# Performance work log

Hardware: AMD Instinct MI355X
Metric: run time of the kernel (lower is better)

The kernel has to match this reference:

```python
import math
import jax, jax.numpy as jnp
from jax import lax

D_MODEL = 1024
BATCH = 2
SEQ = 16384
DEPTH = 4

N_META = 16
CHUNK = 64
CONV_K = 4
N_BRANCH = 4
BRANCH_W = D_MODEL // 2

GDN_DK = 128
GDN_DV = 128
GDN_HEADS = BRANCH_W // GDN_DV

M2_HEADDIM = 64
M2_HEADS = BRANCH_W // M2_HEADDIM
M2_GROUPS = 2
M2_HPG = M2_HEADS // M2_GROUPS
M2_DSTATE = 128

HG_DK = 128
HG_HEADS = BRANCH_W // HG_DK
HG_DV = BRANCH_W // HG_HEADS

S5_GROUP = 16
S5_NG = BRANCH_W // S5_GROUP
S5_P = 64

ALPHA = (2 * DEPTH) ** 0.25
BETA_INIT = (8 * DEPTH) ** -0.25
LN_EPS = 1e-5
RMS_EPS = 1e-6

IN_SIZES = (
    3 * BRANCH_W,
    BRANCH_W,
    GDN_HEADS,
    GDN_HEADS,
    BRANCH_W + 2 * M2_GROUPS * M2_DSTATE,
    BRANCH_W,
    M2_HEADS,
    BRANCH_W,
    BRANCH_W,
    BRANCH_W,
    BRANCH_W,
    BRANCH_W,
    BRANCH_W,
    N_BRANCH * D_MODEL,
)
N_IN = sum(IN_SIZES)
IN_OFFSETS = tuple(sum(IN_SIZES[:i + 1]) for i in range(len(IN_SIZES) - 1))


def layer_norm(x, g, b):
    xf = x.astype(jnp.float32)
    mu = jnp.mean(xf, axis=-1, keepdims=True)
    var = jnp.mean(jnp.square(xf - mu), axis=-1, keepdims=True)
    return ((xf - mu) * lax.rsqrt(var + LN_EPS) * g + b).astype(x.dtype)


def rms_norm(t):
    return t * lax.rsqrt(jnp.mean(jnp.square(t), axis=-1, keepdims=True) + RMS_EPS)


def l2_norm(t):
    return t * lax.rsqrt(jnp.sum(jnp.square(t), axis=-1, keepdims=True) + RMS_EPS)


def heads(t, n):
    return t.reshape(t.shape[:-1] + (n, t.shape[-1] // n))


def causal_conv(x, w):
    L = x.shape[1]
    xp = jnp.pad(x, ((0, 0), (CONV_K - 1, 0), (0, 0)))
    out = xp[:, CONV_K - 1:] * w[CONV_K - 1]
    for j in range(CONV_K - 1):
        out = out + xp[:, j:j + L] * w[j]
    return out


def front_pad_chunks(t, pad):
    t = jnp.pad(t, ((0, 0), (pad, 0)) + ((0, 0),) * (t.ndim - 2))
    return t.reshape((t.shape[0], -1, CHUNK) + t.shape[2:])


def causal_mask(strict=False):
    i = jnp.arange(CHUNK)
    return (i[:, None] > i[None, :]) if strict else (i[:, None] >= i[None, :])


def gated_delta_rule(q, k, v, g, beta):
    L = q.shape[1]
    pad = (-L) % CHUNK
    prep = lambda t: jnp.moveaxis(front_pad_chunks(t, pad), 3, 1)
    q, k, v, g, beta = prep(q), prep(k), prep(v), prep(g), prep(beta)
    gc = jnp.cumsum(g, axis=-1)
    decay = jnp.exp(jnp.where(causal_mask(), gc[..., :, None] - gc[..., None, :], -jnp.inf))
    kb = k * beta[..., None]
    a = jnp.where(causal_mask(True), jnp.einsum('bhnid,bhnjd->bhnij', kb, k) * decay, 0.0)
    system = a + jnp.eye(CHUNK, dtype=a.dtype)
    u = lax.linalg.triangular_solve(system, v * beta[..., None], left_side=True, lower=True, unit_diagonal=True)
    w = lax.linalg.triangular_solve(system, kb * jnp.exp(gc)[..., None], left_side=True, lower=True, unit_diagonal=True)
    qk = jnp.einsum('bhnid,bhnjd->bhnij', q, k) * decay
    q_dec = q * jnp.exp(gc)[..., None]
    k_dec = k * jnp.exp(gc[..., -1:] - gc)[..., None]
    g_tot = jnp.exp(gc[..., -1])

    def step(S, inp):
        u_n, w_n, qk_n, qd_n, kd_n, gt_n = inp
        v_new = u_n - jnp.einsum('bhck,bhkv->bhcv', w_n, S)
        o_n = jnp.einsum('bhck,bhkv->bhcv', qd_n, S) + jnp.einsum('bhij,bhjv->bhiv', qk_n, v_new)
        S = S * gt_n[..., None, None] + jnp.einsum('bhck,bhcv->bhkv', kd_n, v_new)
        return S, o_n

    xs = tuple(jnp.moveaxis(t, 2, 0) for t in (u, w, qk, q_dec, k_dec, g_tot))
    S0 = jnp.zeros(q.shape[:2] + (q.shape[-1], v.shape[-1]), jnp.float32)
    _, o = lax.scan(step, S0, xs)
    o = jnp.moveaxis(o, 0, 2)
    o = jnp.moveaxis(o, 1, 3).reshape(o.shape[0], -1, o.shape[1], o.shape[-1])
    return o[:, pad:]


def ssd_chunked(xdt, a, Bm, Cm):
    L = xdt.shape[1]
    pad = (-L) % CHUNK
    X = front_pad_chunks(xdt, pad)
    Bsz, Nc = X.shape[:2]
    X = X.reshape(Bsz, Nc, CHUNK, M2_GROUPS, M2_HPG, M2_HEADDIM)
    Bc = front_pad_chunks(Bm, pad)
    Cc = front_pad_chunks(Cm, pad)
    a_cum = jnp.cumsum(front_pad_chunks(a, pad).reshape(Bsz, Nc, CHUNK, M2_GROUPS, M2_HPG), axis=2)
    diff = a_cum[:, :, :, None] - a_cum[:, :, None, :]
    Lmat = jnp.exp(jnp.where(causal_mask()[:, :, None, None], diff, -jnp.inf))
    CB = jnp.einsum('bnlgs,bnmgs->bnlmg', Cc, Bc)
    y_diag = jnp.einsum('bnlmgk,bnmgkp->bnlgkp', CB[..., None] * Lmat, X)
    decay_states = jnp.exp(a_cum[:, :, -1:] - a_cum)
    states = jnp.einsum('bnlgs,bnlgkp->bngkps', Bc, X * decay_states[..., None])
    chunk_decay = jnp.exp(a_cum[:, :, -1])

    def step(S, inp):
        st, dc = inp
        return S * dc[..., None, None] + st, S

    S0 = jnp.zeros((Bsz, M2_GROUPS, M2_HPG, M2_HEADDIM, M2_DSTATE), jnp.float32)
    _, S_start = lax.scan(step, S0, (jnp.moveaxis(states, 1, 0), jnp.moveaxis(chunk_decay, 1, 0)))
    S_start = jnp.moveaxis(S_start, 0, 1)
    y_off = jnp.einsum('bnlgs,bngkps->bnlgkp', Cc, S_start) * jnp.exp(a_cum)[..., None]
    y = (y_diag + y_off).reshape(Bsz, Nc * CHUNK, M2_HEADS, M2_HEADDIM)
    return y[:, pad:]


def hgrn2_chunked(q, log_f, k, i):
    L = q.shape[1]
    pad = (-L) % CHUNK
    prep = lambda t: jnp.moveaxis(front_pad_chunks(t, pad), 3, 1)
    q, log_f, k, i = prep(q), prep(log_f), prep(k), prep(i)
    Bsz, H, Nc = q.shape[:3]

    def intra(S, inp):
        q_t, f_t, k_t, i_t = inp
        S = S * f_t[..., None] + k_t[..., None] * i_t[..., None, :]
        return S, jnp.einsum('bhnk,bhnkv->bhnv', q_t, S)

    xs = tuple(jnp.moveaxis(t, 3, 0) for t in (q, jnp.exp(log_f), k, i))
    S_loc, o_intra = lax.scan(intra, jnp.zeros((Bsz, H, Nc, HG_DK, HG_DV), jnp.float32), xs)
    o_intra = jnp.moveaxis(o_intra, 0, 3)
    g_cum = jnp.cumsum(log_f, axis=3)
    chunk_decay = jnp.exp(g_cum[:, :, :, -1])

    def inter(S, inp):
        s_loc, dc = inp
        return S * dc[..., None] + s_loc, S

    _, S_start = lax.scan(inter, jnp.zeros((Bsz, H, HG_DK, HG_DV), jnp.float32),
                          (jnp.moveaxis(S_loc, 2, 0), jnp.moveaxis(chunk_decay, 2, 0)))
    S_start = jnp.moveaxis(S_start, 0, 2)
    o = o_intra + jnp.einsum('bhnck,bhnkv->bhncv', q * jnp.exp(g_cum), S_start)
    o = jnp.moveaxis(o, 1, 3).reshape(Bsz, Nc * CHUNK, H, HG_DV)
    return o[:, pad:]


def s5_ssm(u, A_re, A_im, B_re, B_im, C_re, C_im, D, log_dt):
    f = lambda t: t.astype(jnp.float32)
    A_re, A_im, B_re, B_im, C_re, C_im, D = map(f, (A_re, A_im, B_re, B_im, C_re, C_im, D))
    Bsz, L, _ = u.shape
    ug = u.reshape(Bsz, L, S5_NG, S5_GROUP)
    dt = jnp.exp(f(log_dt))[:, None]
    mag = jnp.exp(A_re * dt)
    lam_re, lam_im = mag * jnp.cos(A_im * dt), mag * jnp.sin(A_im * dt)
    den = jnp.square(A_re) + jnp.square(A_im)
    nr, ni = lam_re - 1.0, lam_im
    z_re, z_im = (nr * A_re + ni * A_im) / den, (ni * A_re - nr * A_im) / den
    Bb_re = z_re[..., None] * B_re - z_im[..., None] * B_im
    Bb_im = z_re[..., None] * B_im + z_im[..., None] * B_re
    bu_re = jnp.einsum('gpc,blgc->lbgp', Bb_re, ug)
    bu_im = jnp.einsum('gpc,blgc->lbgp', Bb_im, ug)
    a_re = jnp.broadcast_to(lam_re, (L, 1, S5_NG, S5_P))
    a_im = jnp.broadcast_to(lam_im, (L, 1, S5_NG, S5_P))

    def combine(e1, e2):
        a1r, a1i, b1r, b1i = e1
        a2r, a2i, b2r, b2i = e2
        return (a1r * a2r - a1i * a2i, a1r * a2i + a1i * a2r,
                a2r * b1r - a2i * b1i + b2r, a2r * b1i + a2i * b1r + b2i)

    _, _, x_re, x_im = lax.associative_scan(combine, (a_re, a_im, bu_re, bu_im), axis=0)
    y = jnp.einsum('gcp,lbgp->blgc', C_re, x_re) - jnp.einsum('gcp,lbgp->blgc', C_im, x_im)
    return y.reshape(Bsz, L, BRANCH_W) + D * u


def hybrid_layer(h, w_in, gdn_conv_w, gdn_A_log, gdn_dt_bias, gdn_norm_w,
                 m2_conv_w, m2_conv_b, m2_dt_bias, m2_A_log, m2_D, m2_norm_w,
                 hg_lb, hg_norm_w,
                 s5_A_re, s5_A_im, s5_B_re, s5_B_im, s5_C_re, s5_C_im, s5_D, s5_log_dt,
                 s5_glu_w1, s5_glu_w2, w_branch, w_out, ln_g, ln_b):
    f32 = lambda t: t.astype(jnp.float32)
    Bsz, L, _ = h.shape
    proj = h @ w_in
    (gdn_qkv, gdn_z, gdn_b, gdn_a, m2_xbc, m2_z, m2_dt,
     hg_q, hg_f, hg_i, hg_z, s5_u, s5_z, gates) = jnp.split(proj, IN_OFFSETS, axis=-1)

    qkv = jax.nn.silu(causal_conv(f32(gdn_qkv), f32(gdn_conv_w)))
    q, k, v = jnp.split(qkv, 3, axis=-1)
    q = l2_norm(heads(q, GDN_HEADS)) * GDN_DK ** -0.5
    k = l2_norm(heads(k, GDN_HEADS))
    v = heads(v, GDN_HEADS)
    beta = jax.nn.sigmoid(f32(gdn_b))
    g = -jnp.exp(f32(gdn_A_log)) * jax.nn.softplus(f32(gdn_a) + f32(gdn_dt_bias))
    o_a = gated_delta_rule(q, k, v, g, beta)
    y_a = (rms_norm(o_a) * f32(gdn_norm_w)).reshape(Bsz, L, BRANCH_W) * jax.nn.silu(f32(gdn_z))

    xbc = jax.nn.silu(causal_conv(f32(m2_xbc), f32(m2_conv_w)) + f32(m2_conv_b))
    xs, Bm, Cm = jnp.split(xbc, [BRANCH_W, BRANCH_W + M2_GROUPS * M2_DSTATE], axis=-1)
    xs = heads(xs, M2_HEADS)
    Bm, Cm = heads(Bm, M2_GROUPS), heads(Cm, M2_GROUPS)
    dt = jax.nn.softplus(f32(m2_dt) + f32(m2_dt_bias))
# ... rest of the reference not shown
```

## Files before the change

### kernel.hip

```cpp
#include <hip/hip_runtime.h>
#include <hip/hip_cooperative_groups.h>
#include <cstdio>
namespace cg = cooperative_groups;

typedef unsigned short bfu;
using bf16x8 = __attribute__((ext_vector_type(8))) short;
using f32x4 = __attribute__((ext_vector_type(4))) float;
using u16x4 = __attribute__((ext_vector_type(4))) unsigned short;
using u16x8 = __attribute__((ext_vector_type(8))) unsigned short;
#define DI __device__ __forceinline__
#define MFMA16(a, b, c) __builtin_amdgcn_mfma_f32_16x16x32_bf16((a), (b), (c), 0, 0, 0)

#ifndef PH_MASK
#define PH_MASK 0xFFFFFF
#endif
#ifndef MULTI_LAUNCH
#define MULTI_LAUNCH 0
#endif

constexpr int TR = 32896;
constexpr int NCHK = 257;
constexpr int LBATCH = 16448;
constexpr int LDS_BYTES = 73728;
constexpr int NPL = 18;
// ... 379 lines not shown
    bfu* dst = rawQ + which * (64 * 136) + c8;
#pragma unroll
    for (int r = 0; r < 16; ++r) {
      u16x8 o;
#pragma unroll
      for (int c = 0; c < 8; ++c) {
        float v = wt[0][c] * bf2f(xr[r][c]) + wt[1][c] * bf2f(xr[r + 1][c]) + wt[2][c] * bf2f(xr[r + 2][c]) + wt[3][c] * bf2f(xr[r + 3][c]);
        o[c] = f2bf(siluf(v));
      }
      *(u16x8*)(dst + (t0 + r) * 136) = o;
    }
  }
  if (w == 3) {
    const float* ps = Ps + (r0 + lane) * 16;
    float be = sigm(ps[h]);
    float gl = -expf(p.in[6][layer * 4 + h]) * softplusf(ps[4 + h] + p.in[7][layer * 4 + h]);
    float s = wave_scan_incl(gl, lane);
    sm[128 + lane] = be;
    sm[192 + lane] = s;
  }
  __syncthreads();
  if (tid < 128) {
    int row = tid & 63, mat = tid >> 6;
    const bfu* rp = rawQ + mat * (64 * 136) + row * 136;
    float ss = 0.f;
    for (int c = 0; c < 128; ++c) { float v = bf2f(rp[c]); ss += v * v; }
    float sc = rsqrtf(ss + 1e-6f);
    if (mat == 0) sc *= 0.08838834764831845f;
    sm[mat * 64 + row] = sc;
  }
  __syncthreads();
  if (tid < 64) { float be = sm[128 + tid]; sm[256 + tid] = be; sm[320 + tid] = be * sm[64 + tid] * expf(sm[192 + tid]); }
  {
    bf16x8 kf[4], qf[4];
#pragma unroll
    for (int ks = 0; ks < 4; ++ks) {
      kf[ks] = *(const bf16x8*)(rawK + (16 * w + fr) * 136 + ks * 32 + fq * 8);
      qf[ks] = *(const bf16x8*)(rawQ + (16 * w + fr) * 136 + ks * 32 + fq * 8);
    }
    bfu* AMg = Xb + 32768;
    for (int tj = 0; tj < 4; ++tj) {
      if (tj <= w) {
        f32x4 akk = {0.f, 0.f, 0.f, 0.f}, aqk = {0.f, 0.f, 0.f, 0.f};
#pragma unroll
        for (int ks = 0; ks < 4; ++ks) {
          bf16x8 bk = *(const bf16x8*)(rawK + (16 * tj + fr) * 136 + ks * 32 + fq * 8);
          akk = MFMA16(kf[ks], bk, akk);
          aqk = MFMA16(qf[ks], bk, aqk);
        }
        int j = 16 * tj + fr;
        float rkj = sm[64 + j], gcj = sm[192 + j];
#pragma unroll
        for (int r = 0; r < 4; ++r) {
          int i = 16 * w + fq * 4 + r;
          float dec = (i >= j) ? expf(sm[192 + i] - gcj) : 0.f;
          aL[i * 68 + j] = (i > j) ? sm[128 + i] * sm[64 + i] * rkj * akk[r] * dec : 0.f;
          AMg[i * 64 + j] = f2bf((i >= j) ? sm[i] * rkj * aqk[r] * dec : 0.f);
        }
      } else {
#pragma unroll
        for (int r = 0; r < 4; ++r) AMg[(16 * w + fq * 4 + r) * 64 + 16 * tj + fr] = 0;
      }
    }
  }
  __syncthreads();
  {
    const bfu* src = (tid < 128) ? (rawV + tid) : (rawK + (tid - 128));
    const float* rs = sm + ((tid < 128) ? 256 : 320);
    float x[64];
#pragma unroll
// ... 10 lines not shown
        u16x8 o;
#pragma unroll
        for (int j = 0; j < 8; ++j) o[j] = f2bf(x[i + j]);
        *(u16x8*)(UT + i) = o;
      }
    } else {
      bfu* Wg = Xb + 8192 + (tid - 128);
#pragma unroll
      for (int i = 0; i < 64; ++i) Wg[i * 128] = f2bf(x[i]);
    }
  }
  {
    bfu* QDg = Xb;
    bfu* KDTg = Xb + 16384;
    float gl_last = sm[192 + 63];
    for (int idx = tid; idx < 8192; idx += 256) { int i = idx >> 7, c = idx & 127; QDg[idx] = f2bf(bf2f(rawQ[i * 136 + c]) * sm[i] * expf(sm[192 + i])); }
    for (int idx = tid; idx < 8192; idx += 256) { int c = idx >> 6, i = idx & 63; KDTg[idx] = f2bf(bf2f(rawK[i * 136 + c]) * sm[64 + i] * expf(gl_last - sm[192 + i])); }
    if (tid < 128) SC[128 + tid] = expf(gl_last);
  }
  __syncthreads();
}

DI void ssd_prep_item(const Params& p, int layer, int item) {
  const int tid = TIDX, lane = tid & 63, w = tid >> 6, fr = lane & 15, fq = lane >> 4;
  const int g = item & 1, cn = item >> 1, n = cn % NCHK;
  const long r0 = (long)cn * 64;
  const bfu* P = (const bfu*)(p.ws + OFF_P);
  const float* Ps = (const float*)(p.ws + OFF_PS);
  bfu* Xb = (bfu*)(p.ws + OFF_X) + (long)cn * 131072;
  float* SCb = (float*)(p.ws + OFF_SC) + (long)cn * 8 * 256;
  bfu* Bm = (bfu*)g_smem;
  bfu* Cm = Bm + 64 * 136;
  float* cb = (float*)(g_smem + 34816);
  float* sm = (float*)(g_smem + 34816 + 17408);
  {
    int hd = g * 4 + w;
    float dtv = softplusf(Ps[(r0 + lane) * 16 + 8 + hd] + p.in[11][layer * 8 + hd]);
    float a = -dtv * expf(p.in[12][layer * 8 + hd]);
    float ac = wave_scan_incl(a, lane);
    sm[w * 64 + lane] = dtv;
    sm[256 + w * 64 + lane] = ac;
  }
  __syncthreads();
  const float* cw = p.in[9] + layer * 4 * 1024;
  const float* cbias = p.in[10] + layer * 1024;
  copy_z(p, P + r0 * 1536 + 1024 + g * 256, 1536, (bfu*)(p.ws + OFF_Z) + r0 * 512 + g * 256, 32);
  {
    const int cg8 = tid & 63, seg = tid >> 6, t0 = seg * 16;
    const int col = (cg8 < 16) ? 512 + g * 128 + cg8 * 8 : (cg8 < 32) ? 768 + g * 128 + (cg8 - 16) * 8 : g * 256 + (cg8 - 32) * 8;
    u16x8 xr[19];
    const bool nohist = (seg == 0 && n == 0);
#pragma unroll
    for (int i = 0; i < 19; ++i) {
// ... 25 lines not shown
        }
        *(u16x8*)(dst + (t0 + r) * 136) = o;
      }
    } else {
      const int hh = (cg8 - 32) >> 3, pp8 = ((cg8 - 32) & 7) * 8;
      bfu* vtb = Xb + 32768 + (g * 4 + hh) * 12288 + 4096;
      const float alast = sm[256 + hh * 64 + 63];
#pragma unroll
      for (int q4 = 0; q4 < 4; ++q4) {
        float dtv[4], ksv[4];
#pragma unroll
        for (int rr = 0; rr < 4; ++rr) {
          int t = t0 + q4 * 4 + rr;
          const bool padrow = (n == 0 && t < 48);
          dtv[rr] = padrow ? 0.f : sm[hh * 64 + t];
          ksv[rr] = expf(alast - sm[256 + hh * 64 + t]);
        }
#pragma unroll
        for (int c = 0; c < 8; ++c) {
          u16x4 oa, ob;
#pragma unroll
          for (int rr = 0; rr < 4; ++rr) {
            int r = q4 * 4 + rr;
            float v = wt[0][c] * bf2f(xr[r][c]) + wt[1][c] * bf2f(xr[r + 1][c]) + wt[2][c] * bf2f(xr[r + 2][c]) + wt[3][c] * bf2f(xr[r + 3][c]) + bias[c];
            float xd = siluf(v) * dtv[rr];
            oa[rr] = f2bf(xd);
            ob[rr] = f2bf(xd * ksv[rr]);
          }
          *(u16x4*)(vtb + (pp8 + c) * 64 + t0 + q4 * 4) = oa;
          *(u16x4*)(vtb + 4096 + (pp8 + c) * 64 + t0 + q4 * 4) = ob;
        }
// ... 19 lines not shown
    }
    bfu* Cg = Xb + g * 16384;
    bfu* BTg = Cg + 8192;
    for (int idx = tid; idx < 8192; idx += 256) Cg[idx] = Cm[(idx >> 7) * 136 + (idx & 127)];
    for (int idx = tid; idx < 8192; idx += 256) BTg[idx] = Bm[(idx & 63) * 136 + (idx >> 6)];
  }
  __syncthreads();
  for (int hh = 0; hh < 4; ++hh) {
    int hd = g * 4 + hh;
    bfu* AMg = Xb + 32768 + hd * 12288;
    float Dh = p.in[13][layer * 8 + hd];
    const float* dtp = sm + hh * 64;
    const float* acp = sm + 256 + hh * 64;
    for (int idx = tid; idx < 4096; idx += 256) {
      int l = idx >> 6, m = idx & 63;
      float v = (m <= l) ? cb[l * 68 + m] * expf(acp[l] - acp[m]) : 0.f;
      if (m == l) v += Dh / dtp[l];
      AMg[idx] = f2bf(v);
    }
    float* sc = SCb + hd * 256;
    float alast = acp[63];
    if (tid < 64) { sc[tid] = expf(acp[tid]); sc[64 + tid] = expf(alast - acp[tid]); }
    else if (tid < 192) sc[128 + (tid - 64)] = expf(alast);
  }
  __syncthreads();
}

DI void hg_prep_item(const Params& p, int layer, int item) {
  const int tid = TIDX, lane = tid & 63, w = tid >> 6, fr = lane & 15, fq = lane >> 4;
  const int h = item & 3, cn = item >> 2;
  const long r0 = (long)cn * 64;
  const bfu* P = (const bfu*)(p.ws + OFF_P);
  const float* lbv = (const float*)(p.ws + OFF_LB);
  bfu* Xb = (bfu*)(p.ws + OFF_X) + (long)item * 28672;
  float* SC = (float*)(p.ws + OFF_SC) + (long)item * 256;
  bfu* Qall = (bfu*)g_smem;
  bfu* Ks = Qall + 160 * 136;
  float* segs = (float*)(g_smem + 60928);
// ... 14 lines not shown
    }
    float lb[8];
    {
      float4 a4 = *(const float4*)(lbv + h * 128 + k8), b4 = *(const float4*)(lbv + h * 128 + k8 + 4);
      lb[0] = a4.x; lb[1] = a4.y; lb[2] = a4.z; lb[3] = a4.w; lb[4] = b4.x; lb[5] = b4.y; lb[6] = b4.z; lb[7] = b4.w;
    }
    float lf[4][8];
    float ssum[8];
#pragma unroll
    for (int c = 0; c < 8; ++c) ssum[c] = 0.f;
#pragma unroll
    for (int r = 0; r < 4; ++r)
#pragma unroll
      for (int c = 0; c < 8; ++c) {
        float zf = bf2f(fr4[r][c]);
        float f = lb[c] + (1.f - lb[c]) * (1.f / (1.f + expf(-zf)));
        lf[r][c] = logf(f);
        ssum[c] += lf[r][c];
      }
    *(float4*)(segs + rs * 128 + k8) = make_float4(ssum[0], ssum[1], ssum[2], ssum[3]);
    *(float4*)(segs + rs * 128 + k8 + 4) = make_float4(ssum[4], ssum[5], ssum[6], ssum[7]);
#pragma unroll
    for (int c = 0; c < 8; ++c) {
      u16x4 o = {ir4[0][c], ir4[1][c], ir4[2][c], ir4[3][c]};
      *(u16x4*)(VTg + (k8 + c) * 64 + t0) = o;
    }
    __syncthreads();
    float Gb[8], G1[8], G2[8], G3[8], GL[8];
#pragma unroll
    for (int c = 0; c < 8; ++c) { Gb[c] = 0.f; G1[c] = 0.f; G2[c] = 0.f; G3[c] = 0.f; GL[c] = 0.f; }
    for (int s2 = 0; s2 < 16; ++s2) {
      float4 a4 = *(const float4*)(segs + s2 * 128 + k8), b4 = *(const float4*)(segs + s2 * 128 + k8 + 4);
// ... 7 lines not shown
        GL[c] += v[c];
      }
    }
    const int Jt = rs >> 2;
    float G[8];
#pragma unroll
    for (int c = 0; c < 8; ++c) G[c] = Gb[c];
#pragma unroll
    for (int r = 0; r < 4; ++r) {
      const int t = t0 + r;
      u16x8 oq, oq1, oq2, oq3, ok;
#pragma unroll
      for (int c = 0; c < 8; ++c) {
        G[c] += lf[r][c];
        float zf = bf2f(fr4[r][c]);
        float kk = (1.f - lb[c]) * (1.f / (1.f + expf(zf)));
        float q = siluf(bf2f(qr4[r][c]));
        oq[c] = f2bf(q * expf(G[c]));
        oq1[c] = f2bf(q * expf(G[c] - G1[c]));
        oq2[c] = f2bf(q * expf(G[c] - G2[c]));
        oq3[c] = f2bf(q * expf(G[c] - G3[c]));
        float GJ = (Jt == 0) ? 0.f : (Jt == 1) ? G1[c] : (Jt == 2) ? G2[c] : G3[c];
        ok[c] = f2bf(kk * expf(fminf(GJ - G[c], 80.f)));
      }
      *(u16x8*)(QDg + t * 128 + k8) = oq;
      *(u16x8*)(Qall + t * 136 + k8) = oq;
      if (t >= 16) *(u16x8*)(Qall + (64 + t - 16) * 136 + k8) = oq1;
      if (t >= 32) *(u16x8*)(Qall + (112 + t - 32) * 136 + k8) = oq2;
      if (t >= 48) *(u16x8*)(Qall + (144 + t - 48) * 136 + k8) = oq3;
      *(u16x8*)(Ks + t * 136 + k8) = ok;
    }
#pragma unroll
    for (int c = 0; c < 8; ++c) {
      float Gc = Gb[c];
      u16x4 o;
#pragma unroll
      for (int r = 0; r < 4; ++r) {
        Gc += lf[r][c];
        float zf = bf2f(fr4[r][c]);
        float kk = (1.f - lb[c]) * (1.f / (1.f + expf(zf)));
        o[r] = f2bf(kk * expf(GL[c] - Gc));
      }
      *(u16x4*)(KDTg + (k8 + c) * 64 + t0) = o;
    }
    if (rs == 0) {
#pragma unroll
      for (int c = 0; c < 8; ++c) SC[128 + k8 + c] = expf(GL[c]);
    }
  }
  __syncthreads();
  for (int J = 0; J < 4; ++J) {
    if (J <= w) {
      int rowbase = (J == 0 ? 0 : J == 1 ? 64 : J == 2 ? 112 : 144) + 16 * (w - J);
      f32x4 a = {0.f, 0.f, 0.f, 0.f};
#pragma unroll
      for (int ks = 0; ks < 4; ++ks) {
        bf16x8 af = *(const bf16x8*)(Qall + (rowbase + fr) * 136 + ks * 32 + fq * 8);
        bf16x8 bk = *(const bf16x8*)(Ks + (16 * J + fr) * 136 + ks * 32 + fq * 8);
        a = MFMA16(af, bk, a);
      }
#pragma unroll
      for (int r = 0; r < 4; ++r) {
// ... 3 lines not shown
    } else {
#pragma unroll
      for (int r = 0; r < 4; ++r) AMg[(16 * w + fq * 4 + r) * 64 + 16 * J + fr] = 0;
    }
  }
  __syncthreads();
}

struct LinArgs {
  const bfu* kdt; long kdt_cs;
  const bfu* vt; long vt_cs;
  const float* sc; long sc_cs;
  bfu* ss; long ss_cs;
  int kt0;
};
struct LinFrags { bf16x8 kf[2]; bf16x8 vf[2][2]; f32x4 dv; };
DI void lin_load(LinFrags& f, const LinArgs& e, int n, int w, int fr, int fq) {
#pragma unroll
  for (int ks = 0; ks < 2; ++ks) f.kf[ks] = *(const bf16x8*)(e.kdt + n * e.kdt_cs + ((e.kt0 + w) * 16 + fr) * 64 + ks * 32 + fq * 8);
#pragma unroll
  for (int jv = 0; jv < 2; ++jv)
#pragma unroll
    for (int ks = 0; ks < 2; ++ks) f.vf[jv][ks] = *(const bf16x8*)(e.vt + n * e.vt_cs + (jv * 16 + fr) * 64 + ks * 32 + fq * 8);
  f.dv = *(const f32x4*)(e.sc + n * e.sc_cs + 128 + (e.kt0 + w) * 16 + fq * 4);
}
template <int NST>
DI void engine_lin(const LinArgs& e) {
  const int tid = TIDX, lane = tid & 63, w = tid >> 6, fr = lane & 15, fq = lane >> 4;
  f32x4 S[2];
#pragma unroll
  for (int jv = 0; jv < 2; ++jv) S[jv] = f32x4{0.f, 0.f, 0.f, 0.f};
  LinFrags f[NST];
#pragma unroll
  for (int s = 0; s < NST - 1; ++s) lin_load(f[s], e, s, w, fr, fq);
  for (int n0 = 0; n0 < NCHK; n0 += NST) {
#pragma unroll
    for (int s = 0; s < NST; ++s) {
      const int n = n0 + s;
      if (n < NCHK) {
        int nl = n + NST - 1; if (nl > NCHK - 1) nl = NCHK - 1;
        lin_load(f[(s + NST - 1) % NST], e, nl, w, fr, fq);
        const LinFrags& c = f[s];
#pragma unroll
        for (int jv = 0; jv < 2; ++jv) {
          u16x4 pk = {f2bf(S[jv][0]), f2bf(S[jv][1]), f2bf(S[jv][2]), f2bf(S[jv][3])};
          *(u16x4*)(e.ss + n * e.ss_cs + (jv * 16 + fr) * 128 + (e.kt0 + w) * 16 + fq * 4) = pk;
        }
#pragma unroll
        for (int jv = 0; jv < 2; ++jv)
#pragma unroll
          for (int r = 0; r < 4; ++r) S[jv][r] *= c.dv[r];
#pragma unroll
        for (int ks = 0; ks < 2; ++ks)
#pragma unroll
          for (int jv = 0; jv < 2; ++jv) S[jv] = MFMA16(c.kf[ks], c.vf[jv][ks], S[jv]);
      }
    }
  }
}

struct GdnArgs {
  const bfu* w; const bfu* kdt; bfu* ut; long cs;
  const float* sc; long sc_cs;
  bfu* ss; long ss_cs;
};
struct GdnFrags { bf16x8 wf[4]; bf16x8 kf[2][2]; u16x4 v[2]; float dv; };
DI void gdn_load(GdnFrags& f, const GdnArgs& e, int n, int w, int fr, int fq) {
#pragma unroll
  for (int ks = 0; ks < 4; ++ks) f.wf[ks] = *(const bf16x8*)(e.w + n * e.cs + (16 * w + fr) * 128 + ks * 32 + fq * 8);
#pragma unroll
// ... 91 lines not shown
#pragma unroll
      for (int r = 0; r < 4; ++r) acc[jv][r] *= rs[r];
  }
#pragma unroll
  for (int ks = 0; ks < 2; ++ks) {
    bf16x8 af = *(const bf16x8*)(am + (16 * w + fr) * 64 + ks * 32 + fq * 8);
#pragma unroll
    for (int jv = 0; jv < NVT; ++jv) {
      bf16x8 vf = *(const bf16x8*)(vt + (jv * 16 + fr) * 64 + ks * 32 + fq * 8);
      acc[jv] = MFMA16(af, vf, acc[jv]);
    }
  }
}
DI void oproj_head128(const bfu* qd, const bfu* am, const bfu* st, const bfu* vt, const bfu* zP, int zld, const float* nw, bfu* Yo) {
  const int tid = TIDX, lane = tid & 63, w = tid >> 6, fr = lane & 15, fq = lane >> 4;
  f32x4 acc[8];
  oproj_core<8, false>(acc, qd, am, st, vt, nullptr, w, fr, fq);
  float ss[4] = {0.f, 0.f, 0.f, 0.f};
#pragma unroll
  for (int jv = 0; jv < 8; ++jv)
#pragma unroll
    for (int r = 0; r < 4; ++r) ss[r] += acc[jv][r] * acc[jv][r];
#pragma unroll
  for (int r = 0; r < 4; ++r) {
    float s = ss[r];
    s += __shfl_xor(s, 1); s += __shfl_xor(s, 2); s += __shfl_xor(s, 4); s += __shfl_xor(s, 8);
    ss[r] = rsqrtf(s * (1.f / 128.f) + 1e-6f);
  }
#pragma unroll
  for (int jv = 0; jv < 8; ++jv) {
    float wv = nw[jv * 16 + fr];
#pragma unroll
    for (int r = 0; r < 4; ++r) {
      int tok = 16 * w + fq * 4 + r;
      float z = bf2f(zP[(long)tok * zld + jv * 16 + fr]);
      Yo[(long)tok * 512 + jv * 16 + fr] = f2bf(acc[jv][r] * ss[r] * wv * siluf(z));
    }
  }
}
DI void oproj_ssd(const bfu* Xb  , int g, const float* SCb, const bfu* SSb, const bfu* zP, const float* nw, bfu* Yo) {
  const int tid = TIDX, lane = tid & 63, w = tid >> 6, fr = lane & 15, fq = lane >> 4;
  f32x4 acc[4][4];
#pragma unroll
  for (int hh = 0; hh < 4; ++hh) {
    int hd = g * 4 + hh;
    oproj_core<4, true>(acc[hh], Xb + g * 16384, Xb + 32768 + hd * 12288, SSb + hd * 8192, Xb + 32768 + hd * 12288 + 4096, SCb + hd * 256, w, fr, fq);
  }
  float ss[4] = {0.f, 0.f, 0.f, 0.f};
#pragma unroll
  for (int hh = 0; hh < 4; ++hh)
#pragma unroll
    for (int jv = 0; jv < 4; ++jv)
#pragma unroll
      for (int r = 0; r < 4; ++r) {
        int tok = 16 * w + fq * 4 + r;
        float z = bf2f(zP[(long)tok * 512 + hh * 64 + jv * 16 + fr]);
        float y = acc[hh][jv][r] * siluf(z);
        acc[hh][jv][r] = y;
        ss[r] += y * y;
      }
#pragma unroll
  for (int r = 0; r < 4; ++r) {
    float s = ss[r];
    s += __shfl_xor(s, 1); s += __shfl_xor(s, 2); s += __shfl_xor(s, 4); s += __shfl_xor(s, 8);
    ss[r] = rsqrtf(s * (1.f / 256.f) + 1e-6f);
  }
#pragma unroll
  for (int hh = 0; hh < 4; ++hh)
#pragma unroll
    for (int jv = 0; jv < 4; ++jv) {
      float wv = nw[hh * 64 + jv * 16 + fr];
#pragma unroll
      for (int r = 0; r < 4; ++r) {
        int tok = 16 * w + fq * 4 + r;
        Yo[(long)tok * 512 + hh * 64 + jv * 16 + fr] = f2bf(acc[hh][jv][r] * ss[r] * wv);
      }
    }
}

DI float geluf(float x) { float u = 0.7978845608028654f * (x + 0.044715f * x * x * x); return 0.5f * x * (1.f + tanhf(u)); }

DI void phase_s5_gemm1(const Params& p) {
  const bfu* U2 = (const bfu*)(p.ws + OFF_U2);
  const bfu* Ms = (const bfu*)(p.ws + OFF_MS);
  float* Xloc = (float*)(p.ws + OFF_XLOC);
  for (int t = BIDX; t < 32 * 17; t += gridDim.x) {
    int g = t / 17, tm = t - g * 17;
    f32x4 acc[4][4];
    zero_acc<4>(acc);
    gemm_tile<4>(acc, U2 + ((long)g * 2176 + tm * 128) * 256, 256, Ms + (long)g * 128 * 256, 256, 256);
    ACC_FOREACH(4, { Xloc[((long)g * 2176 + tm * 128 + trow) * 128 + tcol] = acc[m][n][j]; })
  }
// ... 90 lines not shown
          float z = bf2f(Pz[(long)row * 512 + oc]);
          Yd[(long)row * 512 + oc] = f2bf(acc[m][n][j] * sigm(acc[m][n + 2][j]) * siluf(z));
        }
  }
}
DI void phase_gates(const Params& p) {
  const bfu* h16 = (const bfu*)(p.ws + OFF_H16);
  const bfu* WT = (const bfu*)(p.ws + OFF_WIN);
  bfu* G = (bfu*)(p.ws + OFF_P);
  for (int v = BIDX; v < 320 * 32; v += gridDim.x) {
    int tm, tn;
    if (!tile_map(v, 32, tm, tn)) continue;
    f32x4 acc[4][4];
    zero_acc<4>(acc);
    gemm_tile<4>(acc, h16 + (long)tm * 128 * 1024, 1024, WT + (long)(6656 + tn * 128) * 1024, 1024, 1024);
    ACC_FOREACH(4, { G[(long)(tm * 128 + trow) * 4096 + tn * 128 + tcol] = f2bf(sigm(acc[m][n][j])); })
  }
}
DI void phase_merge(const Params& p) {
  const bfu* WbT = (const bfu*)(p.ws + OFF_WB);
  const bfu* Y = (const bfu*)(p.ws + OFF_Y);
  const bfu* G = (const bfu*)(p.ws + OFF_P);
  bfu* mixed = (bfu*)(p.ws + OFF_H16);
  for (int v = BIDX; v < 320 * 8; v += gridDim.x) {
    int tm, tn;
    if (!tile_map(v, 8, tm, tn)) continue;
    f32x4 tot[4][4];
    zero_acc<4>(tot);
    for (int b = 0; b < 4; ++b) {
      f32x4 acc[4][4];
      zero_acc<4>(acc);
      gemm_tile<4>(acc, Y + ((long)b * TR + tm * 128) * 512, 512, WbT + (long)(b * 1024 + tn * 128) * 512, 512, 512);
      ACC_FOREACH(4, { tot[m][n][j] += bf2f(G[(long)(tm * 128 + trow) * 4096 + b * 1024 + tn * 128 + tcol]) * acc[m][n][j]; })
    }
    ACC_FOREACH(4, { mixed[(long)(tm * 128 + trow) * 1024 + tn * 128 + tcol] = f2bf(tot[m][n][j]); })
  }
}
DI void phase_out(const Params& p) {
  const bfu* mixed = (const bfu*)(p.ws + OFF_H16);
  const bfu* WoT = (const bfu*)(p.ws + OFF_WO);
  float* h32 = (float*)(p.ws + OFF_H32);
  const float ALPHA = 1.6817928305074290f;
  for (int v = BIDX; v < 320 * 8; v += gridDim.x) {
    int tm, tn;
    if (!tile_map(v, 8, tm, tn)) continue;
    f32x4 acc[4][4];
    zero_acc<4>(acc);
    gemm_tile<4>(acc, mixed + (long)tm * 128 * 1024, 1024, WoT + (long)tn * 128 * 1024, 1024, 1024);
// ... 26 lines not shown
        e.sc = SC + ((long)(b * NCHK) * 4 + h) * 256; e.sc_cs = 4 * 256;
        e.ss = Y + (long)TR * 512 + ((long)(b * NCHK) * 4 + h) * 16384 + sl * 32 * 128; e.ss_cs = 4 * 16384;
        engine_gdn<4>(e);
      } else phase_proj(p, 2048, 1536, 0, false, 32);
      break;
    case 4:
      for (int it = bid; it < 2056; it += gridDim.x) {
        int h = it & 3; long r0 = (long)(it >> 2) * 64;
        const bfu* base = Xb + (long)it * 36864;
        oproj_head128(base, base + 32768, Y + (long)TR * 512 + (long)it * 16384, base + 24576,
                      Zb + r0 * 512 + h * 128, 512, p.in[8] + layer * 128, Y + r0 * 512 + h * 128);
      }
      break;
    case 5: for (int it = bid; it < 1028; it += gridDim.x) ssd_prep_item(p, layer, it); break;
    case 6:
      if (bid < 64) {
        int b = bid >> 5, hd = (bid >> 2) & 7, sl = (bid >> 1) & 1, kh = bid & 1, g = hd >> 2;
        LinArgs e;
        const bfu* base = Xb + (long)(b * NCHK) * 131072;
        e.kdt = base + g * 16384 + 8192; e.kdt_cs = 131072;
        e.vt = base + 32768 + hd * 12288 + 8192 + sl * 32 * 64; e.vt_cs = 131072;
        e.sc = SC + ((long)(b * NCHK) * 8 + hd) * 256; e.sc_cs = 8 * 256;
        e.ss = Y + (long)2 * TR * 512 + ((long)(b * NCHK) * 8 + hd) * 8192 + sl * 32 * 128; e.ss_cs = 8 * 8192;
        e.kt0 = kh * 4;
        engine_lin<7>(e);
      } else phase_proj(p, 3584, 2048, 0, false, 64);
      break;
    case 7:
      for (int it = bid; it < 1028; it += gridDim.x) {
        int g = it & 1; long cn = it >> 1; long r0 = cn * 64;
        oproj_ssd(Xb + cn * 131072, g, SC + cn * 8 * 256, Y + (long)2 * TR * 512 + cn * 8 * 8192,
                  Zb + r0 * 512 + g * 256, p.in[14] + layer * 512 + g * 256, Y + (long)TR * 512 + r0 * 512 + g * 256);
      }
      break;
    case 8: for (int it = bid; it < 2056; it += gridDim.x) hg_prep_item(p, layer, it); break;
    case 9:
      if (bid < 64) {
        int b = bid >> 5, h = (bid >> 3) & 3, sl = (bid >> 1) & 3, kh = bid & 1;
        LinArgs e;
        const bfu* base = Xb + ((long)(b * NCHK) * 4 + h) * 28672;
        e.kdt = base + 8192; e.kdt_cs = 4 * 28672;
        e.vt = base + 20480 + sl * 32 * 64; e.vt_cs = 4 * 28672;
        e.sc = SC + ((long)(b * NCHK) * 4 + h) * 256; e.sc_cs = 4 * 256;
        bfu* ssb = b == 0 ? (Y + (long)3 * TR * 512) : (Xb + (long)2056 * 28672);
        e.ss = ssb + (long)h * 16384 + sl * 32 * 128; e.ss_cs = 4 * 16384;
        e.kt0 = kh * 4;
        engine_lin<7>(e);
      } else phase_proj(p, 5632, 1024, 1, false, 64);
      break;
    case 10:
      for (int it = bid; it < 2056; it += gridDim.x) {
        int h = it & 3; int cn = it >> 2; long r0 = (long)cn * 64;
        int b = cn / NCHK, n = cn - b * NCHK;
        const bfu* base = Xb + (long)it * 28672;
        const bfu* ssb = b == 0 ? (Y + (long)3 * TR * 512) : (Xb + (long)2056 * 28672);
        oproj_head128(base, base + 16384, ssb + ((long)n * 4 + h) * 16384, base + 20480,
                      Zb + r0 * 512 + h * 128, 512, p.in[16] + layer * 128, Y + (long)2 * TR * 512 + r0 * 512 + h * 128);
      }
      break;
    case 11: phase_s5_gemm1(p); break;
    case 12: phase_s5_scan(p, layer); break;
    case 13: phase_s5_gemm2(p); break;
    case 14: phase_glu(p); break;
// ... 130 lines not shown
```

Before: 16.20 ms.

## Split linear-state scans across more blocks, vectorize epilogues, use fast exp

Swaps expf/logf for __expf/__logf across the GDN, SSD and HGRN2 prep code to cut transcendental cost. The linear-recurrence engine now handles one 16-wide value slice per block instead of two, so the scan phases use 128 blocks instead of 64, with a deeper prefetch pipeline. The o-projection epilogues stage accumulators through LDS so that z loads, norm weights and outputs use row-contiguous vector accesses. The gate matrix is stored in a 4-row interleaved layout so gate writes and reads become 4-wide vectors. This trades some accuracy from the fast intrinsics and extra LDS traffic for better parallelism and coalescing.

```diff
diff --git a/kernel.hip b/kernel.hip
--- a/kernel.hip
+++ b/kernel.hip
@@ -417,7 +417,7 @@
   if (w == 3) {
     const float* ps = Ps + (r0 + lane) * 16;
     float be = sigm(ps[h]);
-    float gl = -expf(p.in[6][layer * 4 + h]) * softplusf(ps[4 + h] + p.in[7][layer * 4 + h]);
+    float gl = -__expf(p.in[6][layer * 4 + h]) * softplusf(ps[4 + h] + p.in[7][layer * 4 + h]);
     float s = wave_scan_incl(gl, lane);
     sm[128 + lane] = be;
     sm[192 + lane] = s;
@@ -433,7 +433,7 @@
     sm[mat * 64 + row] = sc;
   }
   __syncthreads();
-  if (tid < 64) { float be = sm[128 + tid]; sm[256 + tid] = be; sm[320 + tid] = be * sm[64 + tid] * expf(sm[192 + tid]); }
+  if (tid < 64) { float be = sm[128 + tid]; sm[256 + tid] = be; sm[320 + tid] = be * sm[64 + tid] * __expf(sm[192 + tid]); }
   {
     bf16x8 kf[4], qf[4];
 #pragma unroll
@@ -456,7 +456,7 @@
 #pragma unroll
         for (int r = 0; r < 4; ++r) {
           int i = 16 * w + fq * 4 + r;
-          float dec = (i >= j) ? expf(sm[192 + i] - gcj) : 0.f;
+          float dec = (i >= j) ? __expf(sm[192 + i] - gcj) : 0.f;
           aL[i * 68 + j] = (i > j) ? sm[128 + i] * sm[64 + i] * rkj * akk[r] * dec : 0.f;
           AMg[i * 64 + j] = f2bf((i >= j) ? sm[i] * rkj * aqk[r] * dec : 0.f);
         }
@@ -497,9 +497,9 @@
     bfu* QDg = Xb;
     bfu* KDTg = Xb + 16384;
     float gl_last = sm[192 + 63];
-    for (int idx = tid; idx < 8192; idx += 256) { int i = idx >> 7, c = idx & 127; QDg[idx] = f2bf(bf2f(rawQ[i * 136 + c]) * sm[i] * expf(sm[192 + i])); }
-    for (int idx = tid; idx < 8192; idx += 256) { int c = idx >> 6, i = idx & 63; KDTg[idx] = f2bf(bf2f(rawK[i * 136 + c]) * sm[64 + i] * expf(gl_last - sm[192 + i])); }
-    if (tid < 128) SC[128 + tid] = expf(gl_last);
+    for (int idx = tid; idx < 8192; idx += 256) { int i = idx >> 7, c = idx & 127; QDg[idx] = f2bf(bf2f(rawQ[i * 136 + c]) * sm[i] * __expf(sm[192 + i])); }
+    for (int idx = tid; idx < 8192; idx += 256) { int c = idx >> 6, i = idx & 63; KDTg[idx] = f2bf(bf2f(rawK[i * 136 + c]) * sm[64 + i] * __expf(gl_last - sm[192 + i])); }
+    if (tid < 128) SC[128 + tid] = __expf(gl_last);
   }
   __syncthreads();
 }
@@ -519,7 +519,7 @@
   {
     int hd = g * 4 + w;
     float dtv = softplusf(Ps[(r0 + lane) * 16 + 8 + hd] + p.in[11][layer * 8 + hd]);
-    float a = -dtv * expf(p.in[12][layer * 8 + hd]);
+    float a = -dtv * __expf(p.in[12][layer * 8 + hd]);
     float ac = wave_scan_incl(a, lane);
     sm[w * 64 + lane] = dtv;
     sm[256 + w * 64 + lane] = ac;
@@ -575,7 +575,7 @@
           int t = t0 + q4 * 4 + rr;
           const bool padrow = (n == 0 && t < 48);
           dtv[rr] = padrow ? 0.f : sm[hh * 64 + t];
-          ksv[rr] = expf(alast - sm[256 + hh * 64 + t]);
+          ksv[rr] = __expf(alast - sm[256 + hh * 64 + t]);
         }
 #pragma unroll
         for (int c = 0; c < 8; ++c) {
@@ -625,14 +625,14 @@
     const float* acp = sm + 256 + hh * 64;
     for (int idx = tid; idx < 4096; idx += 256) {
       int l = idx >> 6, m = idx & 63;
-      float v = (m <= l) ? cb[l * 68 + m] * expf(acp[l] - acp[m]) : 0.f;
+      float v = (m <= l) ? cb[l * 68 + m] * __expf(acp[l] - acp[m]) : 0.f;
       if (m == l) v += Dh / dtp[l];
       AMg[idx] = f2bf(v);
     }
     float* sc = SCb + hd * 256;
     float alast = acp[63];
-    if (tid < 64) { sc[tid] = expf(acp[tid]); sc[64 + tid] = expf(alast - acp[tid]); }
-    else if (tid < 192) sc[128 + (tid - 64)] = expf(alast);
+    if (tid < 64) { sc[tid] = __expf(acp[tid]); sc[64 + tid] = __expf(alast - acp[tid]); }
+    else if (tid < 192) sc[128 + (tid - 64)] = __expf(alast);
   }
   __syncthreads();
 }
@@ -677,8 +677,8 @@
 #pragma unroll
       for (int c = 0; c < 8; ++c) {
         float zf = bf2f(fr4[r][c]);
-        float f = lb[c] + (1.f - lb[c]) * (1.f / (1.f + expf(-zf)));
-        lf[r][c] = logf(f);
+        float f = lb[c] + (1.f - lb[c]) * (1.f / (1.f + __expf(-zf)));
+        lf[r][c] = __logf(f);
         ssum[c] += lf[r][c];
       }
     *(float4*)(segs + rs * 128 + k8) = make_float4(ssum[0], ssum[1], ssum[2], ssum[3]);
@@ -716,14 +716,14 @@
       for (int c = 0; c < 8; ++c) {
         G[c] += lf[r][c];
         float zf = bf2f(fr4[r][c]);
-        float kk = (1.f - lb[c]) * (1.f / (1.f + expf(zf)));
+        float kk = (1.f - lb[c]) * (1.f / (1.f + __expf(zf)));
         float q = siluf(bf2f(qr4[r][c]));
-        oq[c] = f2bf(q * expf(G[c]));
-        oq1[c] = f2bf(q * expf(G[c] - G1[c]));
-        oq2[c] = f2bf(q * expf(G[c] - G2[c]));
-        oq3[c] = f2bf(q * expf(G[c] - G3[c]));
+        oq[c] = f2bf(q * __expf(G[c]));
+        oq1[c] = f2bf(q * __expf(G[c] - G1[c]));
+        oq2[c] = f2bf(q * __expf(G[c] - G2[c]));
+        oq3[c] = f2bf(q * __expf(G[c] - G3[c]));
         float GJ = (Jt == 0) ? 0.f : (Jt == 1) ? G1[c] : (Jt == 2) ? G2[c] : G3[c];
-        ok[c] = f2bf(kk * expf(fminf(GJ - G[c], 80.f)));
+        ok[c] = f2bf(kk * __expf(fminf(GJ - G[c], 80.f)));
       }
       *(u16x8*)(QDg + t * 128 + k8) = oq;
       *(u16x8*)(Qall + t * 136 + k8) = oq;
@@ -740,14 +740,14 @@
       for (int r = 0; r < 4; ++r) {
         Gc += lf[r][c];
         float zf = bf2f(fr4[r][c]);
-        float kk = (1.f - lb[c]) * (1.f / (1.f + expf(zf)));
-        o[r] = f2bf(kk * expf(GL[c] - Gc));
+        float kk = (1.f - lb[c]) * (1.f / (1.f + __expf(zf)));
+        o[r] = f2bf(kk * __expf(GL[c] - Gc));
       }
       *(u16x4*)(KDTg + (k8 + c) * 64 + t0) = o;
     }
     if (rs == 0) {
 #pragma unroll
-      for (int c = 0; c < 8; ++c) SC[128 + k8 + c] = expf(GL[c]);
+      for (int c = 0; c < 8; ++c) SC[128 + k8 + c] = __expf(GL[c]);
     }
   }
   __syncthreads();
@@ -781,22 +781,18 @@
   bfu* ss; long ss_cs;
   int kt0;
 };
-struct LinFrags { bf16x8 kf[2]; bf16x8 vf[2][2]; f32x4 dv; };
+struct LinFrags { bf16x8 kf[2]; bf16x8 vf[2]; f32x4 dv; };
 DI void lin_load(LinFrags& f, const LinArgs& e, int n, int w, int fr, int fq) {
 #pragma unroll
   for (int ks = 0; ks < 2; ++ks) f.kf[ks] = *(const bf16x8*)(e.kdt + n * e.kdt_cs + ((e.kt0 + w) * 16 + fr) * 64 + ks * 32 + fq * 8);
 #pragma unroll
-  for (int jv = 0; jv < 2; ++jv)
-#pragma unroll
-    for (int ks = 0; ks < 2; ++ks) f.vf[jv][ks] = *(const bf16x8*)(e.vt + n * e.vt_cs + (jv * 16 + fr) * 64 + ks * 32 + fq * 8);
+  for (int ks = 0; ks < 2; ++ks) f.vf[ks] = *(const bf16x8*)(e.vt + n * e.vt_cs + fr * 64 + ks * 32 + fq * 8);
   f.dv = *(const f32x4*)(e.sc + n * e.sc_cs + 128 + (e.kt0 + w) * 16 + fq * 4);
 }
 template <int NST>
 DI void engine_lin(const LinArgs& e) {
   const int tid = TIDX, lane = tid & 63, w = tid >> 6, fr = lane & 15, fq = lane >> 4;
-  f32x4 S[2];
-#pragma unroll
-  for (int jv = 0; jv < 2; ++jv) S[jv] = f32x4{0.f, 0.f, 0.f, 0.f};
+  f32x4 S = f32x4{0.f, 0.f, 0.f, 0.f};
   LinFrags f[NST];
 #pragma unroll
   for (int s = 0; s < NST - 1; ++s) lin_load(f[s], e, s, w, fr, fq);
@@ -808,19 +804,12 @@
         int nl = n + NST - 1; if (nl > NCHK - 1) nl = NCHK - 1;
         lin_load(f[(s + NST - 1) % NST], e, nl, w, fr, fq);
         const LinFrags& c = f[s];
-#pragma unroll
-        for (int jv = 0; jv < 2; ++jv) {
-          u16x4 pk = {f2bf(S[jv][0]), f2bf(S[jv][1]), f2bf(S[jv][2]), f2bf(S[jv][3])};
-          *(u16x4*)(e.ss + n * e.ss_cs + (jv * 16 + fr) * 128 + (e.kt0 + w) * 16 + fq * 4) = pk;
-        }
-#pragma unroll
-        for (int jv = 0; jv < 2; ++jv)
-#pragma unroll
-          for (int r = 0; r < 4; ++r) S[jv][r] *= c.dv[r];
-#pragma unroll
-        for (int ks = 0; ks < 2; ++ks)
-#pragma unroll
-          for (int jv = 0; jv < 2; ++jv) S[jv] = MFMA16(c.kf[ks], c.vf[jv][ks], S[jv]);
+        u16x4 pk = {f2bf(S[0]), f2bf(S[1]), f2bf(S[2]), f2bf(S[3])};
+        *(u16x4*)(e.ss + n * e.ss_cs + fr * 128 + (e.kt0 + w) * 16 + fq * 4) = pk;
+#pragma unroll
+        for (int r = 0; r < 4; ++r) S[r] *= c.dv[r];
+#pragma unroll
+        for (int ks = 0; ks < 2; ++ks) S = MFMA16(c.kf[ks], c.vf[ks], S);
       }
     }
   }
@@ -942,68 +931,76 @@
 }
 DI void oproj_head128(const bfu* qd, const bfu* am, const bfu* st, const bfu* vt, const bfu* zP, int zld, const float* nw, bfu* Yo) {
   const int tid = TIDX, lane = tid & 63, w = tid >> 6, fr = lane & 15, fq = lane >> 4;
+  const int row = 16 * w + (lane >> 2), q = lane & 3;
+  u16x8 zr[4];
+#pragma unroll
+  for (int i = 0; i < 4; ++i) zr[i] = *(const u16x8*)(zP + (long)row * zld + q * 32 + i * 8);
   f32x4 acc[8];
   oproj_core<8, false>(acc, qd, am, st, vt, nullptr, w, fr, fq);
-  float ss[4] = {0.f, 0.f, 0.f, 0.f};
+  float* T = (float*)g_smem;
 #pragma unroll
   for (int jv = 0; jv < 8; ++jv)
 #pragma unroll
-    for (int r = 0; r < 4; ++r) ss[r] += acc[jv][r] * acc[jv][r];
-#pragma unroll
-  for (int r = 0; r < 4; ++r) {
-    float s = ss[r];
-    s += __shfl_xor(s, 1); s += __shfl_xor(s, 2); s += __shfl_xor(s, 4); s += __shfl_xor(s, 8);
-    ss[r] = rsqrtf(s * (1.f / 128.f) + 1e-6f);
-  }
-#pragma unroll
-  for (int jv = 0; jv < 8; ++jv) {
-    float wv = nw[jv * 16 + fr];
-#pragma unroll
-    for (int r = 0; r < 4; ++r) {
-      int tok = 16 * w + fq * 4 + r;
-      float z = bf2f(zP[(long)tok * zld + jv * 16 + fr]);
-      Yo[(long)tok * 512 + jv * 16 + fr] = f2bf(acc[jv][r] * ss[r] * wv * siluf(z));
-    }
+    for (int r = 0; r < 4; ++r) T[(16 * w + fq * 4 + r) * 132 + jv * 16 + fr] = acc[jv][r];
+  float o[32];
+  float ss = 0.f;
+#pragma unroll
+  for (int i = 0; i < 8; ++i) {
+    f32x4 v = *(const f32x4*)(T + row * 132 + q * 32 + i * 4);
+#pragma unroll
+    for (int j = 0; j < 4; ++j) { o[i * 4 + j] = v[j]; ss += v[j] * v[j]; }
+  }
+  ss += __shfl_xor(ss, 1); ss += __shfl_xor(ss, 2);
+  const float rs = rsqrtf(ss * (1.f / 128.f) + 1e-6f);
+#pragma unroll
+  for (int i = 0; i < 4; ++i) {
+    u16x8 res;
+    f32x4 w0 = *(const f32x4*)(nw + q * 32 + i * 8), w1 = *(const f32x4*)(nw + q * 32 + i * 8 + 4);
+#pragma unroll
+    for (int j = 0; j < 8; ++j) {
+      float wv = j < 4 ? w0[j & 3] : w1[j & 3];
+      res[j] = f2bf(o[i * 8 + j] * rs * wv * siluf(bf2f(zr[i][j])));
+    }
+    *(u16x8*)(Yo + (long)row * 512 + q * 32 + i * 8) = res;
   }
 }
 DI void oproj_ssd(const bfu* Xb  , int g, const float* SCb, const bfu* SSb, const bfu* zP, const float* nw, bfu* Yo) {
   const int tid = TIDX, lane = tid & 63, w = tid >> 6, fr = lane & 15, fq = lane >> 4;
-  f32x4 acc[4][4];
+  const int row = 16 * w + (lane >> 2), q = lane & 3;
+  float* T = (float*)g_smem;
 #pragma unroll
   for (int hh = 0; hh < 4; ++hh) {
     int hd = g * 4 + hh;
-    oproj_core<4, true>(acc[hh], Xb + g * 16384, Xb + 32768 + hd * 12288, SSb + hd * 8192, Xb + 32768 + hd * 12288 + 4096, SCb + hd * 256, w, fr, fq);
-  }
-  float ss[4] = {0.f, 0.f, 0.f, 0.f};
-#pragma unroll
-  for (int hh = 0; hh < 4; ++hh)
+    f32x4 acc[4];
+    oproj_core<4, true>(acc, Xb + g * 16384, Xb + 32768 + hd * 12288, SSb + hd * 8192, Xb + 32768 + hd * 12288 + 4096, SCb + hd * 256, w, fr, fq);
 #pragma unroll
     for (int jv = 0; jv < 4; ++jv)
 #pragma unroll
-      for (int r = 0; r < 4; ++r) {
-        int tok = 16 * w + fq * 4 + r;
-        float z = bf2f(zP[(long)tok * 512 + hh * 64 + jv * 16 + fr]);
-        float y = acc[hh][jv][r] * siluf(z);
-        acc[hh][jv][r] = y;
-        ss[r] += y * y;
-      }
-#pragma unroll
-  for (int r = 0; r < 4; ++r) {
-    float s = ss[r];
-    s += __shfl_xor(s, 1); s += __shfl_xor(s, 2); s += __shfl_xor(s, 4); s += __shfl_xor(s, 8);
-    ss[r] = rsqrtf(s * (1.f / 256.f) + 1e-6f);
-  }
-#pragma unroll
-  for (int hh = 0; hh < 4; ++hh)
-#pragma unroll
-    for (int jv = 0; jv < 4; ++jv) {
-      float wv = nw[hh * 64 + jv * 16 + fr];
-#pragma unroll
-      for (int r = 0; r < 4; ++r) {
-        int tok = 16 * w + fq * 4 + r;
-        Yo[(long)tok * 512 + hh * 64 + jv * 16 + fr] = f2bf(acc[hh][jv][r] * ss[r] * wv);
-      }
-    }
+      for (int r = 0; r < 4; ++r) T[(16 * w + fq * 4 + r) * 260 + hh * 64 + jv * 16 + fr] = acc[jv][r];
+  }
+  float ss = 0.f;
+  float o[64];
+#pragma unroll
+  for (int i = 0; i < 8; ++i) {
+    u16x8 z = *(const u16x8*)(zP + (long)row * 512 + q * 64 + i * 8);
+    f32x4 v0 = *(const f32x4*)(T + row * 260 + q * 64 + i * 8), v1 = *(const f32x4*)(T + row * 260 + q * 64 + i * 8 + 4);
+#pragma unroll
+    for (int j = 0; j < 8; ++j) {
+      float y = (j < 4 ? v0[j & 3] : v1[j & 3]) * siluf(bf2f(z[j]));
+      o[i * 8 + j] = y;
+      ss += y * y;
+    }
+  }
+  ss += __shfl_xor(ss, 1); ss += __shfl_xor(ss, 2);
+  const float rs = rsqrtf(ss * (1.f / 256.f) + 1e-6f);
+#pragma unroll
+  for (int i = 0; i < 8; ++i) {
+    u16x8 res;
+    f32x4 w0 = *(const f32x4*)(nw + q * 64 + i * 8), w1 = *(const f32x4*)(nw + q * 64 + i * 8 + 4);
+#pragma unroll
+    for (int j = 0; j < 8; ++j) res[j] = f2bf(o[i * 8 + j] * rs * (j < 4 ? w0[j & 3] : w1[j & 3]));
+    *(u16x8*)(Yo + (long)row * 512 + q * 64 + i * 8) = res;
+  }
 }
 
 DI float geluf(float x) { float u = 0.7978845608028654f * (x + 0.044715f * x * x * x); return 0.5f * x * (1.f + tanhf(u)); }
@@ -1124,7 +1121,17 @@
     f32x4 acc[4][4];
     zero_acc<4>(acc);
     gemm_tile<4>(acc, h16 + (long)tm * 128 * 1024, 1024, WT + (long)(6656 + tn * 128) * 1024, 1024, 1024);
-    ACC_FOREACH(4, { G[(long)(tm * 128 + trow) * 4096 + tn * 128 + tcol] = f2bf(sigm(acc[m][n][j])); })
+    {
+      const int lane = TIDX & 63, wid = TIDX >> 6, wr = wid >> 1, wc = wid & 1, fr = lane & 15, fq = lane >> 4;
+#pragma unroll
+      for (int m = 0; m < 4; ++m)
+#pragma unroll
+        for (int n = 0; n < 4; ++n) {
+          const int row4 = (tm * 128 + wr * 64 + m * 16 + fq * 4) >> 2, col = tn * 128 + wc * 64 + n * 16 + fr;
+          u16x4 pk = {f2bf(sigm(acc[m][n][0])), f2bf(sigm(acc[m][n][1])), f2bf(sigm(acc[m][n][2])), f2bf(sigm(acc[m][n][3]))};
+          *(u16x4*)(G + ((long)row4 * 4096 + col) * 4) = pk;
+        }
+    }
   }
 }
 DI void phase_merge(const Params& p) {
@@ -1141,7 +1148,18 @@
       f32x4 acc[4][4];
       zero_acc<4>(acc);
       gemm_tile<4>(acc, Y + ((long)b * TR + tm * 128) * 512, 512, WbT + (long)(b * 1024 + tn * 128) * 512, 512, 512);
-      ACC_FOREACH(4, { tot[m][n][j] += bf2f(G[(long)(tm * 128 + trow) * 4096 + b * 1024 + tn * 128 + tcol]) * acc[m][n][j]; })
+      {
+        const int lane = TIDX & 63, wid = TIDX >> 6, wr = wid >> 1, wc = wid & 1, fr = lane & 15, fq = lane >> 4;
+#pragma unroll
+        for (int m = 0; m < 4; ++m)
+#pragma unroll
+          for (int n = 0; n < 4; ++n) {
+            const int row4 = (tm * 128 + wr * 64 + m * 16 + fq * 4) >> 2, col = b * 1024 + tn * 128 + wc * 64 + n * 16 + fr;
+            u16x4 gk = *(const u16x4*)(G + ((long)row4 * 4096 + col) * 4);
+#pragma unroll
+            for (int j = 0; j < 4; ++j) tot[m][n][j] += bf2f(gk[j]) * acc[m][n][j];
+          }
+      }
     }
     ACC_FOREACH(4, { mixed[(long)(tm * 128 + trow) * 1024 + tn * 128 + tcol] = f2bf(tot[m][n][j]); })
   }
@@ -1198,17 +1216,17 @@
       break;
     case 5: for (int it = bid; it < 1028; it += gridDim.x) ssd_prep_item(p, layer, it); break;
     case 6:
-      if (bid < 64) {
-        int b = bid >> 5, hd = (bid >> 2) & 7, sl = (bid >> 1) & 1, kh = bid & 1, g = hd >> 2;
+      if (bid < 128) {
+        int b = bid >> 6, hd = (bid >> 3) & 7, sl = (bid >> 1) & 3, kh = bid & 1, g = hd >> 2;
         LinArgs e;
         const bfu* base = Xb + (long)(b * NCHK) * 131072;
         e.kdt = base + g * 16384 + 8192; e.kdt_cs = 131072;
-        e.vt = base + 32768 + hd * 12288 + 8192 + sl * 32 * 64; e.vt_cs = 131072;
+        e.vt = base + 32768 + hd * 12288 + 8192 + sl * 16 * 64; e.vt_cs = 131072;
         e.sc = SC + ((long)(b * NCHK) * 8 + hd) * 256; e.sc_cs = 8 * 256;
-        e.ss = Y + (long)2 * TR * 512 + ((long)(b * NCHK) * 8 + hd) * 8192 + sl * 32 * 128; e.ss_cs = 8 * 8192;
+        e.ss = Y + (long)2 * TR * 512 + ((long)(b * NCHK) * 8 + hd) * 8192 + sl * 16 * 128; e.ss_cs = 8 * 8192;
         e.kt0 = kh * 4;
-        engine_lin<7>(e);
-      } else phase_proj(p, 3584, 2048, 0, false, 64);
+        engine_lin<9>(e);
+      } else phase_proj(p, 3584, 2048, 0, false, 128);
       break;
     case 7:
       for (int it = bid; it < 1028; it += gridDim.x) {
@@ -1219,18 +1237,18 @@
       break;
     case 8: for (int it = bid; it < 2056; it += gridDim.x) hg_prep_item(p, layer, it); break;
     case 9:
-      if (bid < 64) {
-        int b = bid >> 5, h = (bid >> 3) & 3, sl = (bid >> 1) & 3, kh = bid & 1;
+      if (bid < 128) {
+        int b = bid >> 6, h = (bid >> 4) & 3, sl = (bid >> 1) & 7, kh = bid & 1;
         LinArgs e;
         const bfu* base = Xb + ((long)(b * NCHK) * 4 + h) * 28672;
         e.kdt = base + 8192; e.kdt_cs = 4 * 28672;
-        e.vt = base + 20480 + sl * 32 * 64; e.vt_cs = 4 * 28672;
+        e.vt = base + 20480 + sl * 16 * 64; e.vt_cs = 4 * 28672;
         e.sc = SC + ((long)(b * NCHK) * 4 + h) * 256; e.sc_cs = 4 * 256;
         bfu* ssb = b == 0 ? (Y + (long)3 * TR * 512) : (Xb + (long)2056 * 28672);
-        e.ss = ssb + (long)h * 16384 + sl * 32 * 128; e.ss_cs = 4 * 16384;
+        e.ss = ssb + (long)h * 16384 + sl * 16 * 128; e.ss_cs = 4 * 16384;
         e.kt0 = kh * 4;
-        engine_lin<7>(e);
-      } else phase_proj(p, 5632, 1024, 1, false, 64);
+        engine_lin<9>(e);
+      } else phase_proj(p, 5632, 1024, 1, false, 128);
       break;
     case 10:
       for (int it = bid; it < 2056; it += gridDim.x) {
```

After: 15.26 ms. 1.06x faster.
